# Kernel tuning notes

Measured on AMD Instinct MI355X. Metric: run time of the kernel, lower is better.

## Reference

```python
import math
import jax, jax.numpy as jnp
from jax import lax

D_MODEL = 1024
BATCH = 8
SEQ = 4096
DEPTH = 2

GRID_W = 64
CTX_LEN = 256
N_MOD = 6
EPS = 1e-6
ATTN_WIDTH = D_MODEL // 2
LRU_WIDTH = D_MODEL // 4
SGU_WIDTH = D_MODEL - ATTN_WIDTH - LRU_WIDTH
ATTN_HEADS = 4
ATTN_V_DIM = ATTN_WIDTH // ATTN_HEADS
ATTN_QK_DIM = ATTN_V_DIM // 2
ROPE_AXIS_DIM = ATTN_QK_DIM // 2
ROPE_THETA = 10000.0
Q_BLOCK = 128
LRU_HEADS = 4
LRU_BLOCK = LRU_WIDTH // LRU_HEADS
CONV_WIDTH = 4
CONV_PAD_L = 1
LRU_C = 8.0
SGU_GROUPS = 4
SGU_GROUP_DIM = SGU_WIDTH // SGU_GROUPS
CHUNK = 128
FFN_HIDDEN = -(-8 * D_MODEL // (3 * 256)) * 256
Q0 = 0
K0 = ATTN_WIDTH
V0 = 2 * ATTN_WIDTH
LX0 = 3 * ATTN_WIDTH
LG0 = LX0 + LRU_WIDTH
SU0 = LG0 + LRU_WIDTH
SV0 = SU0 + SGU_WIDTH
PROJ_WIDTH = SV0 + SGU_WIDTH


def rmsnorm(x, g):
    xf = x.astype(jnp.float32)
    y = xf * lax.rsqrt(jnp.mean(xf * xf, axis=-1, keepdims=True) + EPS)
    return (y * g).astype(x.dtype)


def modulate(h, shift, scale):
    return h * (1 + scale) + shift


def axial_rope_tables(t_len):
    rows = t_len // GRID_W
    row = jnp.repeat(jnp.arange(rows), GRID_W).astype(jnp.float32)
    col = jnp.tile(jnp.arange(GRID_W), rows).astype(jnp.float32)
    n = ROPE_AXIS_DIM // 2
    inv = ROPE_THETA ** (-jnp.arange(n, dtype=jnp.float32) / n)
    ang_r = row[:, None] * inv[None, :]
    ang_c = col[:, None] * inv[None, :]
    return (jnp.cos(ang_r), jnp.sin(ang_r), jnp.cos(ang_c), jnp.sin(ang_c))


def _rotate(x, cos, sin):
    n = x.shape[-1] // 2
    x1, x2 = x[..., :n], x[..., n:]
    cos = cos[None, :, None, :]
    sin = sin[None, :, None, :]
    return jnp.concatenate([x1 * cos - x2 * sin, x1 * sin + x2 * cos], axis=-1)


def apply_rope(x, tabs):
    cr, sr, cc, sc = tabs
    xr = _rotate(x[..., :ROPE_AXIS_DIM], cr, sr)
    xc = _rotate(x[..., ROPE_AXIS_DIM:], cc, sc)
    return jnp.concatenate([xr, xc], axis=-1).astype(x.dtype)


def diff_attention(q1, q2, k1, k2, v, lam):
    scale = ATTN_QK_DIM ** -0.5
    s1 = jnp.einsum('bqhd,bkhd->bhqk', q1, k1).astype(jnp.float32) * scale
    s2 = jnp.einsum('bqhd,bkhd->bhqk', q2, k2).astype(jnp.float32) * scale
    w = jax.nn.softmax(s1, axis=-1) - lam * jax.nn.softmax(s2, axis=-1)
    return jnp.einsum('bhqk,bkhe->bqhe', w.astype(v.dtype), v)


def attention_mixer(pl, pc, lam_q, lam_k, g_attn, lam_init, tabs, need_ctx):
    B, T = pl.shape[0], pl.shape[1]
    Tc = pc.shape[1]
    H2 = 2 * ATTN_HEADS
    ql = apply_rope(pl[..., Q0:K0].reshape(B, T, H2, ATTN_QK_DIM), tabs)
    kl = apply_rope(pl[..., K0:V0].reshape(B, T, H2, ATTN_QK_DIM), tabs)
    vl = pl[..., V0:LX0].reshape(B, T, ATTN_HEADS, ATTN_V_DIM)
    qc = pc[..., Q0:K0].reshape(B, Tc, H2, ATTN_QK_DIM)
    kc = pc[..., K0:V0].reshape(B, Tc, H2, ATTN_QK_DIM)
    vc = pc[..., V0:LX0].reshape(B, Tc, ATTN_HEADS, ATTN_V_DIM)
    lq = lam_q.astype(jnp.float32)
    lk = lam_k.astype(jnp.float32)
    lam = jnp.exp(jnp.sum(lq[0] * lk[0])) - jnp.exp(jnp.sum(lq[1] * lk[1])) + lam_init
    k1 = jnp.concatenate([kc[:, :, 0::2], kl[:, :, 0::2]], axis=1)
    k2 = jnp.concatenate([kc[:, :, 1::2], kl[:, :, 1::2]], axis=1)
    v = jnp.concatenate([vc, vl], axis=1)
    nb = T // Q_BLOCK
    qb = ql.reshape(B, nb, Q_BLOCK, H2, ATTN_QK_DIM).swapaxes(0, 1)
    ol = lax.map(lambda q: diff_attention(q[:, :, 0::2], q[:, :, 1::2], k1, k2, v, lam), qb)
    ol = ol.swapaxes(0, 1).reshape(B, T, ATTN_HEADS, ATTN_V_DIM)

    def post(o):
        o = rmsnorm(o, g_attn) * (1.0 - lam_init)
        return o.reshape(o.shape[0], o.shape[1], ATTN_WIDTH)

    yl = post(ol)
    yc = None
    if need_ctx:
        oc = diff_attention(qc[:, :, 0::2], qc[:, :, 1::2], kc[:, :, 0::2], kc[:, :, 1::2], vc, lam)
        yc = post(oc)
    return yl, yc


def short_conv(x, w, b):
    T = x.shape[1]
    xp = jnp.pad(x, ((0, 0), (CONV_PAD_L, CONV_WIDTH - 1 - CONV_PAD_L), (0, 0)))
    return sum(xp[:, k:k + T] * w[k] for k in range(CONV_WIDTH)) + b


def block_diag(x, w):
    B, T = x.shape[0], x.shape[1]
    xh = x.reshape(B, T, LRU_HEADS, LRU_BLOCK)
    return jnp.einsum('bthi,hij->bthj', xh, w).reshape(B, T, LRU_WIDTH)


def _combine(e1, e2):
    a1, b1 = e1
    a2, b2 = e2
    return a1 * a2, a2 * b1 + b2


def linear_scan(a, bt, h0, reverse):
    idx = -1 if reverse else 0
    bt = bt.at[:, idx].add(a[:, idx] * h0)
    _, h = lax.associative_scan(_combine, (a, bt), reverse=reverse, axis=1)
    return h


def rglru_direction(xc, w_a, b_a, w_x, b_x, lam, h0, reverse):
    xf = xc.astype(jnp.float32)
    r = jax.nn.sigmoid(block_diag(xf, w_a) + b_a)
    i = jax.nn.sigmoid(block_diag(xf, w_x) + b_x)
    log_a = -LRU_C * r * jax.nn.softplus(-lam)
    a = jnp.exp(log_a)
    bt = jnp.sqrt(jnp.maximum(-jnp.expm1(2.0 * log_a), 0.0)) * (i * xf)
    h = linear_scan(a, bt, h0, reverse)
    final = h[:, 0] if reverse else h[:, -1]
    return h, final


def rglru_mixer(pl, pc, conv_w, conv_b, w_a, b_a, w_x, b_x, lam, need_ctx):
    cl = short_conv(pl[..., LX0:LG0], conv_w, conv_b)
    cc = short_conv(pc[..., LX0:LG0], conv_w, conv_b)
    B = pl.shape[0]
    h0 = jnp.zeros((B, LRU_WIDTH), jnp.float32)
    hl_sum = 0
    hc_sum = 0
    for d, rev in enumerate((False, True)):
        h_c, s_c = rglru_direction(cc, w_a[d], b_a[d], w_x[d], b_x[d], lam[d], h0, rev)
        h_l, _ = rglru_direction(cl, w_a[d], b_a[d], w_x[d], b_x[d], lam[d], s_c, rev)
        hl_sum = hl_sum + h_l
        hc_sum = hc_sum + h_c
    yl = hl_sum.astype(pl.dtype) * jax.nn.gelu(pl[..., LG0:SU0])
    yc = hc_sum.astype(pc.dtype) * jax.nn.gelu(pc[..., LG0:SU0]) if need_ctx else None
    return yl, yc


def sgu_mixer(p, g, w_s, b_s):
    B, T = p.shape[0], p.shape[1]
    u = jax.nn.gelu(p[..., SU0:SV0])
    v = jax.nn.gelu(p[..., SV0:PROJ_WIDTH])
    vn = rmsnorm(v.reshape(B, T, SGU_GROUPS, SGU_GROUP_DIM), g.reshape(SGU_GROUPS, SGU_GROUP_DIM))
    vc = vn.reshape(B, T // CHUNK, CHUNK, SGU_GROUPS, SGU_GROUP_DIM)
    m = jnp.einsum('gpq,bnqgc->bnpgc', w_s, vc) + b_s.T[:, :, None]
    return u * m.reshape(B, T, SGU_WIDTH)


def swiglu(h, wg, wu, wd):
    return (jax.nn.silu(h @ wg) * (h @ wu)) @ wd


def setup_inputs(seed: int = 0) -> dict:
    key = jax.random.key(seed)
    ks = jax.random.split(key, 28)
    f32 = jnp.float32
    L = DEPTH

    def nrm(k, shape, s):
        return jax.random.normal(k, shape, f32) * s

    u = jax.random.uniform(ks[16], (L, 2, LRU_WIDTH), f32, 0.9, 0.999)
    sig = u ** (1.0 / LRU_C)
    lru_lambda = jnp.log(sig) - jnp.log1p(-sig)
    return {
        'x': nrm(ks[0], (BATCH, SEQ, D_MODEL), 1.0),
        'c': nrm(ks[1], (BATCH, D_MODEL), 1.0),
        'ctx': nrm(ks[2], (BATCH, CTX_LEN, D_MODEL), 1.0),
        'c_ctx': nrm(ks[3], (D_MODEL,), 1.0),
        'w_ada': nrm(ks[4], (L, D_MODEL, N_MOD * D_MODEL), 0.5 * D_MODEL ** -0.5),
        'b_ada': nrm(ks[5], (L, N_MOD * D_MODEL), 0.02),
        'g_norm1': 1.0 + nrm(ks[6], (L, D_MODEL), 0.02),
        'g_norm2': 1.0 + nrm(ks[7], (L, D_MODEL), 0.02),
        'w_in': nrm(ks[8], (L, D_MODEL, PROJ_WIDTH), D_MODEL ** -0.5),
        'lam_q': nrm(ks[9], (L, 2, ATTN_QK_DIM), 0.1),
        'lam_k': nrm(ks[10], (L, 2, ATTN_QK_DIM), 0.1),
        'g_attn': 1.0 + nrm(ks[11], (L, ATTN_V_DIM), 0.02),
        'conv_w': nrm(ks[12], (L, CONV_WIDTH, LRU_WIDTH), CONV_WIDTH ** -0.5),
        'conv_b': nrm(ks[13], (L, LRU_WIDTH), 0.02),
        'w_rg_a': nrm(ks[14], (L, 2, LRU_HEADS, LRU_BLOCK, LRU_BLOCK), LRU_BLOCK ** -0.5),
        'b_rg_a': nrm(ks[15], (L, 2, LRU_WIDTH), 0.02),
        'w_rg_x': nrm(ks[17], (L, 2, LRU_HEADS, LRU_BLOCK, LRU_BLOCK), LRU_BLOCK ** -0.5),
        'b_rg_x': nrm(ks[18], (L, 2, LRU_WIDTH), 0.02),
        'lru_lambda': lru_lambda,
        'g_sgu': 1.0 + nrm(ks[19], (L, SGU_WIDTH), 0.02),
        'w_spatial': nrm(ks[20], (L, SGU_GROUPS, CHUNK, CHUNK), CHUNK ** -0.5),
        'b_spatial': 1.0 + nrm(ks[21], (L, SGU_GROUPS, CHUNK), 0.02),
        'w_out': nrm(ks[22], (L, D_MODEL, D_MODEL), D_MODEL ** -0.5),
        'w_ffn_gate': nrm(ks[23], (L, D_MODEL, FFN_HIDDEN), D_MODEL ** -0.5),
        'w_ffn_up': nrm(ks[24], (L, D_MODEL, FFN_HIDDEN), D_MODEL ** -0.5),
        'w_ffn_down': nrm(ks[25], (L, FFN_HIDDEN, D_MODEL), FFN_HIDDEN ** -0.5),
        'g_final': 1.0 + nrm(ks[26], (D_MODEL,), 0.02),
    }


def reference(x, c, ctx, c_ctx, w_ada, b_ada, g_norm1, g_norm2, w_in, lam_q, lam_k, g_attn,
              conv_w, conv_b, w_rg_a, b_rg_a, w_rg_x, b_rg_x, lru_lambda, g_sgu, w_spatial,
              b_spatial, w_out, w_ffn_gate, w_ffn_up, w_ffn_down, g_final):
    S = x.shape[1]
    tabs = axial_rope_tables(S)
    xl, xc = x, ctx
    for l in range(DEPTH):
        last = l == DEPTH - 1
        lam_init = 0.8 - 0.6 * math.exp(-0.3 * l)
        mod_l = jnp.split((jax.nn.silu(c) @ w_ada[l] + b_ada[l])[:, None, :], N_MOD, axis=-1)
        mod_c = jnp.split(jax.nn.silu(c_ctx) @ w_ada[l] + b_ada[l], N_MOD, axis=-1)
        hl = modulate(rmsnorm(xl, g_norm1[l]), mod_l[0], mod_l[1])
        hc = modulate(rmsnorm(xc, g_norm1[l]), mod_c[0], mod_c[1])
        pl = hl @ w_in[l]
        pc = hc @ w_in[l]
        al, ac = attention_mixer(pl, pc, lam_q[l], lam_k[l], g_attn[l], lam_init, tabs, not last)
        rl, rc = rglru_mixer(pl, pc, conv_w[l], conv_b[l], w_rg_a[l], b_rg_a[l], w_rg_x[l],
                             b_rg_x[l], lru_lambda[l], not last)
        sl = sgu_mixer(pl, g_sgu[l], w_spatial[l], b_spatial[l])
        xl = xl + mod_l[2] * (jnp.concatenate([al, rl, sl], axis=-1) @ w_out[l])
        hl2 = modulate(rmsnorm(xl, g_norm2[l]), mod_l[3], mod_l[4])
        xl = xl + mod_l[5] * swiglu(hl2, w_ffn_gate[l], w_ffn_up[l], w_ffn_down[l])
        if not last:
            sc = sgu_mixer(pc, g_sgu[l], w_spatial[l], b_spatial[l])
            xc = xc + mod_c[2] * (jnp.concatenate([ac, rc, sc], axis=-1) @ w_out[l])
            hc2 = modulate(rmsnorm(xc, g_norm2[l]), mod_c[3], mod_c[4])
            xc = xc + mod_c[5] * swiglu(hc2, w_ffn_gate[l], w_ffn_up[l], w_ffn_down[l])
    return rmsnorm(xl, g_final)
```

## Files before the change

kernel.hip:

```cpp
#include <hip/hip_runtime.h>
#include <hip/hip_cooperative_groups.h>
#include <cstdio>
#include <cstdint>
namespace cg = cooperative_groups;

#ifndef MK_SINGLE
#define MK_SINGLE 1
#endif
#ifndef PH_MASK
#define PH_MASK 0xFFFF
#endif
#define EN(k) (((PH_MASK) >> (k)) & 1)
#ifndef PROBE_NDUP
#define PROBE_NDUP 0
#define PROBE_DUP0 0
#define PROBE_DUPSTEP 6
#endif
#ifndef PROBE_ATTREP
#define PROBE_ATTREP 1
#endif
#ifndef ATT_VAR
#define ATT_VAR 0
#endif

// ... 142 lines not shown
            PG8_WAIT_L(8); PG8_BAR; PG8_WAIT_L(0); PG8_MMA(0, 0, At, B0); PG8_BAR; PG8_SCHED;
            PG8_LDB(B1, 0, 1); PG8_STAGE(PG8_SB(0, 0), b2, voffB);
            PG8_BAR; PG8_WAIT_L(0); PG8_MMA(0, 1, At, B1); PG8_BAR;
            PG8_LDA(At, 0, 1); PG8_STAGE(PG8_SA(0, 0), a2, voffA);
            PG8_BAR; PG8_WAIT_L(0); PG8_MMA(1, 0, At, B0); PG8_BAR; PG8_SCHED;
            PG8_STAGE(PG8_SB(0, 1), b2 + hstep, voffB);
            PG8_WAIT_V(6); PG8_BAR; PG8_MMA(1, 1, At, B1); PG8_BAR;
            PG8_LDB(B0, 1, 0); PG8_SCHED; PG8_LDA(At, 1, 0); PG8_STAGE(PG8_SA(0, 1), a2 + hstep, voffA);
            PG8_WAIT_L(8); PG8_BAR; PG8_WAIT_L(0); PG8_MMA(0, 0, At, B0); PG8_BAR; PG8_SCHED;
            PG8_LDB(B1, 1, 1); PG8_STAGE(PG8_SB(1, 0), b3, voffB);
            PG8_BAR; PG8_WAIT_L(0); PG8_MMA(0, 1, At, B1); PG8_BAR;
            PG8_LDA(At, 1, 1); PG8_STAGE(PG8_SA(1, 0), a3, voffA);
            PG8_BAR; PG8_WAIT_L(0); PG8_MMA(1, 0, At, B0); PG8_BAR; PG8_SCHED;
            PG8_STAGE(PG8_SB(1, 1), b3 + hstep, voffB);
            PG8_WAIT_V(6); PG8_BAR; PG8_MMA(1, 1, At, B1); PG8_BAR;
            }
        }
        if constexpr (ALIGN_EPI) { if (wr == 0) PG8_BAR; }
        if constexpr (!Epi::AFTER_DRAIN) { E(acc, cur, wr, wc, fr, fq); S.done(cur); }
        if (!has_next) break;
#pragma unroll
        for (int a = 0; a < 2; ++a)
#pragma unroll
            for (int b = 0; b < 2; ++b)
#pragma unroll
                for (int m = 0; m < 4; ++m)
#pragma unroll
                    for (int n = 0; n < 2; ++n) acc[a][b][m][n] = (f32x4){0.f, 0.f, 0.f, 0.f};
        cur = nxt; cA = nA; cB = nB; ++ui;
        if constexpr (ALIGN_EPI) { if (wr == 1) PG8_BAR; }
    }
    PG8_WAIT_V(0);
    if constexpr (!ALIGN_EPI) { if (wr == 0) PG8_BAR; }
    PG8_BAR;
    if constexpr (Epi::AFTER_DRAIN) { E.fused(acc, cur, wr, wc, fr, fq, lds, wid, lane); S.done(cur); }
#undef PG8_SA
#undef PG8_SB
#undef PG8_STAGE
#undef PG8_LDA
#undef PG8_LDB
#undef PG8_MMA
#undef PG8_WAIT_V
#undef PG8_WAIT_L
#undef PG8_BAR
#undef PG8_SCHED
}
}
namespace pg8 {
struct Order {
    int nM, nN, nwg, G, c, skip;
    __device__ void init(int nM_, int N, int G_, int c_, int skip_) { nM = nM_; nN = N / BM; nwg = nM * nN; G = G_; c = c_; skip = skip_; }
    __device__ bool next(int i, Unit& u) const {
        const long L = (long)i * G + c; if (L >= nwg) return false;
        int wgid = (int)L; { const int q = nwg / NXCD, r = nwg % NXCD, xcd = wgid % NXCD, off = wgid / NXCD; wgid = (xcd < r ? xcd * (q + 1) : r * (q + 1) + (xcd - r) * q) + off; }
        const int nig = WGM * nN, gid = wgid / nig, fm = gid * WGM, gsz = (nM - fm) < WGM ? (nM - fm) : WGM;
        u.pm = fm + ((wgid % nig) % gsz); u.pn = (wgid % nig) / gsz;
        if (skip) u.pm = u.pm + u.pm / 16 + 1;
        return true;
    }
    __device__ __forceinline__ void a_ready(const Unit&) const {}
    __device__ __forceinline__ void done(const Unit&) const {}
};
}

using pg8::f32x4; using pg8::u32x4; using pg8::bf16_t; using pg8::bf16x8;
__device__ __forceinline__ float row_rstd(const float* rowss, size_t row) {
    const f32x4* rs = (const f32x4*)(rowss + row * 16);
    const f32x4 s4 = (rs[0] + rs[1]) + (rs[2] + rs[3]);
    return rsqrtf(((s4.x + s4.y) + (s4.z + s4.w)) * (1.f / 1024.f) + 1e-6f);
}
__device__ __forceinline__ void rows_rstd(const float* rowss, int pm, int wr, int fr, float (&rstd)[2][4]) {
#pragma unroll
    for (int ai = 0; ai < 2; ++ai)
#pragma unroll
      for (int mh = 0; mh < 2; ++mh) { f32x4 t[2][4];
#pragma unroll
        for (int m2 = 0; m2 < 2; ++m2) { const f32x4* rs = (const f32x4*)(rowss + ((size_t)pm * 256 + ai * 128 + wr * 64 + (mh * 2 + m2) * 16 + fr) * 16);
#pragma unroll
            for (int k = 0; k < 4; ++k) t[m2][k] = rs[k]; }
        asm volatile("" ::: "memory");
#pragma unroll
        for (int m2 = 0; m2 < 2; ++m2) { const f32x4 s4 = (t[m2][0] + t[m2][1]) + (t[m2][2] + t[m2][3]); rstd[ai][mh * 2 + m2] = rsqrtf(((s4.x + s4.y) + (s4.z + s4.w)) * (1.f / 1024.f) + 1e-6f); } }
}
struct EpiInProj {
    static constexpr bool PERM = false, AFTER_DRAIN = false;
    bf16_t* P; const float* rowss; const float* sW; const float* ropeC; const float* ropeS;
    __device__ __forceinline__ void operator()(const f32x4 (&acc)[2][2][4][2], const pg8::Unit& u, int wr, int wc, int fr, int fq) const {
        const int b = u.pm / 17, j17 = u.pm - b * 17; const bool ctx = (j17 == 0); const int ms = ctx ? 8 : b;
        const int colb = u.pn * 256 + wc * 32 + 4 * fq;
        const int mode = (u.pn < 4) ? (ctx ? 0 : 1) : (u.pn >= 7 ? 2 : 0);
        f32x4 bv[2][2];
#pragma unroll
        for (int bj = 0; bj < 2; ++bj)
#pragma unroll
            for (int n = 0; n < 2; ++n) bv[bj][n] = *(const f32x4*)(sW + ms * PW + colb + bj * 128 + n * 16);
#pragma unroll
        for (int ai = 0; ai < 2; ++ai) {
#pragma unroll
            for (int m = 0; m < 4; ++m) {
                const int rt = ai * 128 + wr * 64 + m * 16 + fr; const size_t row = (size_t)u.pm * 256 + rt;
                float rstd;
                { const f32x4* rs = (const f32x4*)(rowss + row * 16); const f32x4 t0 = rs[0], t1 = rs[1], t2 = rs[2], t3 = rs[3];
                  const f32x4 s4 = (t0 + t1) + (t2 + t3); rstd = rsqrtf(((s4.x + s4.y) + (s4.z + s4.w)) * (1.f / 1024.f) + 1e-6f); }
                f32x4 v[2][2];
#pragma unroll
                for (int bj = 0; bj < 2; ++bj)
#pragma unroll
                    for (int n = 0; n < 2; ++n) v[bj][n] = acc[ai][bj][m][n] * rstd + bv[bj][n];
                if (mode == 1) {
                    const int tl = (j17 - 1) * 256 + rt; const int pos = (wc & 1) ? (tl & 63) : (tl >> 6);
                    const f32x4 c4 = *(const f32x4*)(ropeC + pos * 16 + 4 * fq), s4 = *(const f32x4*)(ropeS + pos * 16 + 4 * fq);
#pragma unroll
                    for (int bj = 0; bj < 2; ++bj) { const f32x4 x1 = v[bj][0], x2 = v[bj][1]; v[bj][0] = x1 * c4 - x2 * s4; v[bj][1] = x1 * s4 + x2 * c4; }
                } else if (mode == 2) {
#pragma unroll
                    for (int bj = 0; bj < 2; ++bj)
#pragma unroll
                        for (int n = 0; n < 2; ++n) { f32x4 t = v[bj][n]; t.x = gelu_tanh(t.x); t.y = gelu_tanh(t.y); t.z = gelu_tanh(t.z); t.w = gelu_tanh(t.w); v[bj][n] = t; }
                }
                bf16_t* rp = P + row * PW + colb;
#pragma unroll
                for (int bj = 0; bj < 2; ++bj)
#pragma unroll
                    for (int n = 0; n < 2; ++n) { u32x2 w; w.x = cvtpk(v[bj][n].x, v[bj][n].y); w.y = cvtpk(v[bj][n].z, v[bj][n].w); *(u32x2*)(rp + bj * 128 + n * 16) = w; }
            }
        }
    }
};
struct EpiSwiGLU {
    static constexpr bool PERM = true, AFTER_DRAIN = false;
    bf16_t* H; const float* rowss; const float* sW;
    __device__ __forceinline__ void operator()(const f32x4 (&acc)[2][2][4][2], const pg8::Unit& u, int wr, int wc, int fr, int fq) const {
        const int b = u.pm / 17, j17 = u.pm - b * 17; const int ms = (j17 == 0) ? 8 : b;
        const int colb = wc * 32 + 8 * fq;
        f32x4 bg[2], bu[2];
#pragma unroll
        for (int n = 0; n < 2; ++n) { bg[n] = *(const f32x4*)(sW + ms * NF + u.pn * 256 + colb + 4 * n); bu[n] = *(const f32x4*)(sW + ms * NF + u.pn * 256 + 128 + colb + 4 * n); }
        float rstd_[2][4]; rows_rstd(rowss, u.pm, wr, fr, rstd_);
#pragma unroll
        for (int ai = 0; ai < 2; ++ai)
#pragma unroll
            for (int m = 0; m < 4; ++m) {
                const int rt = ai * 128 + wr * 64 + m * 16 + fr; const size_t row = (size_t)u.pm * 256 + rt;
                const float rstd = rstd_[ai][m];
                f32x4 hm[2];
#pragma unroll
                for (int n = 0; n < 2; ++n) { const f32x4 g = acc[ai][0][m][n] * rstd + bg[n], up = acc[ai][1][m][n] * rstd + bu[n];
                    hm[n].x = silu_f(g.x) * up.x; hm[n].y = silu_f(g.y) * up.y; hm[n].z = silu_f(g.z) * up.z; hm[n].w = silu_f(g.w) * up.w; }
                u32x4 w; w.x = cvtpk(hm[0].x, hm[0].y); w.y = cvtpk(hm[0].z, hm[0].w); w.z = cvtpk(hm[1].x, hm[1].y); w.w = cvtpk(hm[1].z, hm[1].w);
                *(u32x4*)(H + row * FH + u.pn * 128 + colb) = w;
            }
    }
};
template <int MODE> struct EpiRes {
    static constexpr bool PERM = true, AFTER_DRAIN = false;
    const float* xin_lat; const float* xin_ctx; float* xo_lat; float* xo_ctx;
    const float* gate; const float* gp; const float* scp;
    const float* gn; const float* scn; bf16_t* A; float* rowss; int write_a; int xbf;
    __device__ __forceinline__ void operator()(const f32x4 (&acc)[2][2][4][2], const pg8::Unit& u, int wr, int wc, int fr, int fq) const {
        const int b = u.pm / 17, j17 = u.pm - b * 17; const bool ctx = (j17 == 0); const int ms = ctx ? 8 : b;
        const float* xi = ctx ? xin_ctx + (size_t)b * CTXL * DM : xin_lat + ((size_t)b * SEQ + (size_t)(j17 - 1) * 256) * DM;
        float* xo = ctx ? xo_ctx + (size_t)b * CTXL * DM : xo_lat + ((size_t)b * SEQ + (size_t)(j17 - 1) * 256) * DM;
        const int colb = u.pn * 256 + wc * 32 + 8 * fq;
        float ss[2][4];
#pragma unroll
        for (int ai = 0; ai < 2; ++ai)
#pragma unroll
            for (int m = 0; m < 4; ++m) ss[ai][m] = 0.f;
#pragma unroll
        for (int bj = 0; bj < 2; ++bj) {
            const int col = colb + bj * 128;
            f32x4 gv[2], fc[2], rf[2];
#pragma unroll
            for (int n = 0; n < 2; ++n) { gv[n] = *(const f32x4*)(gate + ms * NMOD + col + 4 * n);
                if (write_a) fc[n] = *(const f32x4*)(gn + col + 4 * n) * (*(const f32x4*)(scn + ms * NMOD + col + 4 * n) + 1.f); else fc[n] = (f32x4){0.f, 0.f, 0.f, 0.f};
                if (MODE == 1) { const f32x4 f = *(const f32x4*)(gp + col + 4 * n) * (*(const f32x4*)(scp + ms * NMOD + col + 4 * n) + 1.f);
                    rf[n].x = __builtin_amdgcn_rcpf(f.x); rf[n].y = __builtin_amdgcn_rcpf(f.y); rf[n].z = __builtin_amdgcn_rcpf(f.z); rf[n].w = __builtin_amdgcn_rcpf(f.w); } }
#pragma unroll
            for (int ai = 0; ai < 2; ++ai) {
                f32x4 xl[4][2];
#pragma unroll
                for (int m = 0; m < 4; ++m) { const int rt = ai * 128 + wr * 64 + m * 16 + fr;
                    if (MODE == 0) { const unsigned xo4 = ((unsigned)rt * DM + (unsigned)col) * 4u;
#pragma unroll
                        for (int n = 0; n < 2; ++n) xl[m][n] = *(const f32x4*)((const char*)xi + (xo4 + 16u * n)); }
                    else { const u32x4 w = *(const u32x4*)((const char*)A + (((unsigned)u.pm * 256u + (unsigned)rt) * DM + (unsigned)col) * 2u);
                        xl[m][0] = (f32x4){bflo(w.x), bfhi(w.x), bflo(w.y), bfhi(w.y)} * rf[0]; xl[m][1] = (f32x4){bflo(w.z), bfhi(w.z), bflo(w.w), bfhi(w.w)} * rf[1]; } }
                asm volatile("" ::: "memory");
#pragma unroll
                for (int m = 0; m < 4; ++m) {
                    const int rt = ai * 128 + wr * 64 + m * 16 + fr;
                    const unsigned xo4 = ((unsigned)rt * DM + (unsigned)col) * 4u;
                    f32x4 xv[2];
#pragma unroll
                    for (int n = 0; n < 2; ++n) { xv[n] = xl[m][n] + gv[n] * acc[ai][bj][m][n];
                        if (MODE == 1 && !xbf) *(f32x4*)((char*)xo + (xo4 + 16u * n)) = xv[n];
                        ss[ai][m] += (xv[n].x * xv[n].x + xv[n].y * xv[n].y) + (xv[n].z * xv[n].z + xv[n].w * xv[n].w); }
                    if (MODE == 1 && xbf) { u32x4 w; w.x = cvtpk(xv[0].x, xv[0].y); w.y = cvtpk(xv[0].z, xv[0].w); w.z = cvtpk(xv[1].x, xv[1].y); w.w = cvtpk(xv[1].z, xv[1].w);
                        *(u32x4*)((char*)xo + ((unsigned)rt * (DM * 4u) + (unsigned)col * 2u)) = w; }
                    if (write_a) { const f32x4 a0 = xv[0] * fc[0], a1 = xv[1] * fc[1];
                        u32x4 w; w.x = cvtpk(a0.x, a0.y); w.y = cvtpk(a0.z, a0.w); w.z = cvtpk(a1.x, a1.y); w.w = cvtpk(a1.z, a1.w);
                        *(u32x4*)((char*)A + (((unsigned)u.pm * 256u + (unsigned)rt) * DM + (unsigned)col) * 2u) = w; }
                }
            }
        }
#pragma unroll
        for (int ai = 0; ai < 2; ++ai)
#pragma unroll
            for (int m = 0; m < 4; ++m) { float s = ss[ai][m]; s += __shfl_xor(s, 16); s += __shfl_xor(s, 32);
                if (fq == 0) rowss[((size_t)u.pm * 256 + ai * 128 + wr * 64 + m * 16 + fr) * 16 + u.pn * 4 + wc] = s; }
    }
};
namespace att {
using s16x4 = __attribute__((ext_vector_type(4))) short;
using f32x16 = __attribute__((ext_vector_type(16))) float;
constexpr int SHM_V = 16384, SHM_K = 8192, OFF_V = 0, OFF_K = 32768, OFF_WS = 49152, OFF_ST = 51200, LDS_TOTAL = OFF_ST + 65536;
constexpr float SCALE = 0.125f, THR = 8.f;
#define KSWZ(row, colB) ((row) * 128 + ((colB) ^ (((row) & 7) << 4)))
#define SBAR() __builtin_amdgcn_sched_barrier(0)
__device__ __forceinline__ int crow(int r, int hi) { return (r & 3) + 8 * (r >> 2) + 4 * hi; }
__device__ __forceinline__ void partialSM(f32x16& p0, f32x16& p1, float& m_reg, float& mn, float& alpha) {
  constexpr float C = SCALE * 1.4426950408889634f;
  float pmax = p0[0];
#pragma unroll
  for (int r = 1; r < 16; ++r) pmax = fmaxf(pmax, p0[r]);
#pragma unroll
  for (int r = 0; r < 16; ++r) pmax = fmaxf(pmax, p1[r]);
  { auto rr = __builtin_amdgcn_permlane32_swap(__float_as_uint(pmax), __float_as_uint(pmax), false, false);
    pmax = fmaxf(__uint_as_float(rr[0]), __uint_as_float(rr[1])); }
  if (__builtin_expect(__all(pmax - m_reg <= THR / SCALE), 1)) { mn = m_reg; alpha = 1.f; }
  else { mn = fmaxf(m_reg, pmax); alpha = __builtin_amdgcn_exp2f((m_reg - mn) * C); m_reg = mn; }
  const float mnC = -mn * C;
#pragma unroll
  for (int r = 0; r < 16; ++r) p0[r] = fmaf(p0[r], C, mnC);
#pragma unroll
  for (int r = 0; r < 16; ++r) p1[r] = fmaf(p1[r], C, mnC);
#pragma unroll
  for (int r = 0; r < 16; ++r) p0[r] = __builtin_amdgcn_exp2f(p0[r]);
}
__device__ __forceinline__ void finishSM(f32x16& p0, f32x16& p1, float alpha, float& l_reg, bf16x8& pa0, bf16x8& pa1, bf16x8& pa2, bf16x8& pa3) {
#pragma unroll
  for (int r = 0; r < 16; ++r) p1[r] = __builtin_amdgcn_exp2f(p1[r]);
  float ps = 0;
#pragma unroll
  for (int r = 0; r < 16; ++r) ps += p0[r];
#pragma unroll
  for (int r = 0; r < 16; ++r) ps += p1[r];
  { auto rr = __builtin_amdgcn_permlane32_swap(__float_as_uint(ps), __float_as_uint(ps), false, false);
    ps = __uint_as_float(rr[0]) + __uint_as_float(rr[1]); }
  l_reg = l_reg * alpha + ps;
#define PK4(P, BASE, OUT) do { unsigned a0 = cvtpk(P[BASE + 0], P[BASE + 1]), a1 = cvtpk(P[BASE + 2], P[BASE + 3]);   \
    unsigned b0 = cvtpk(P[BASE + 4], P[BASE + 5]), b1 = cvtpk(P[BASE + 6], P[BASE + 7]);                              \
    auto r0 = __builtin_amdgcn_permlane32_swap(a0, b0, false, false); auto r1 = __builtin_amdgcn_permlane32_swap(a1, b1, false, false); \
    u32x4 w = {r0[0], r1[0], r0[1], r1[1]}; OUT = *reinterpret_cast<bf16x8*>(&w); } while (0)
  PK4(p0, 0, pa0); PK4(p0, 8, pa1); PK4(p1, 0, pa2); PK4(p1, 8, pa3);
#undef PK4
}
__device__ __forceinline__ void qkt(f32x16& p0, f32x16& p1, const char* Ks, const bf16x8* qr, int r32, int hi) {
  p0 = f32x16{}; p1 = f32x16{};
#pragma unroll
  for (int d0 = 0; d0 < 4; ++d0) { const int cb = d0 * 32 + hi * 16;
    const bf16x8 b0 = *reinterpret_cast<const bf16x8*>(Ks + KSWZ(r32, cb));
    const bf16x8 b1 = *reinterpret_cast<const bf16x8*>(Ks + KSWZ(32 + r32, cb));
    p0 = __builtin_amdgcn_mfma_f32_32x32x16_bf16(b0, qr[d0], p0, 0, 0, 0);
    p1 = __builtin_amdgcn_mfma_f32_32x32x16_bf16(b1, qr[d0], p1, 0, 0, 0); }
}
__device__ __forceinline__ int v_st(int k, int c) { const int kk = (k & ~0xC) | ((k & 4) << 1) | ((k & 8) >> 1); return ((kk >> 3) * 4 + (c >> 5)) * 512 + ((kk & 7) * 32 + (c & 31)) * 2; }
__device__ __forceinline__ int v_rd_base(int lane) { return ((lane & 3) << 3) | (((lane >> 2) & 3) << 6) | (((lane >> 4) & 1) << 5) | (((lane >> 5) & 1) << 8); }
constexpr int v_rd_off(int d0, int ks, int half) { return d0 * 512 + ks * 4096 + half * 2048; }
template <int OFF> __device__ __forceinline__ s16x4 tr_read(int vb) {
  s16x4 r; asm volatile("ds_read_b64_tr_b16 %0, %1 offset:%2" : "=&v"(r) : "v"(vb), "i"(OFF) : "memory"); return r;
}
template <int KS> __device__ __forceinline__ void pv_ks(f32x16* o, int vb, bf16x8 pa) {
  const s16x4 l0 = tr_read<v_rd_off(0, KS, 0)>(vb), h0 = tr_read<v_rd_off(0, KS, 1)>(vb), l1 = tr_read<v_rd_off(1, KS, 0)>(vb), h1 = tr_read<v_rd_off(1, KS, 1)>(vb);
  const s16x4 l2 = tr_read<v_rd_off(2, KS, 0)>(vb), h2 = tr_read<v_rd_off(2, KS, 1)>(vb), l3 = tr_read<v_rd_off(3, KS, 0)>(vb), h3 = tr_read<v_rd_off(3, KS, 1)>(vb);
  asm volatile("s_waitcnt lgkmcnt(0)" ::: "memory"); SBAR();
#define PK(L, H) (bf16x8){L[0], L[1], L[2], L[3], H[0], H[1], H[2], H[3]}
  o[0] = __builtin_amdgcn_mfma_f32_32x32x16_bf16(pa, PK(l0, h0), o[0], 0, 0, 0);
  o[1] = __builtin_amdgcn_mfma_f32_32x32x16_bf16(pa, PK(l1, h1), o[1], 0, 0, 0);
  o[2] = __builtin_amdgcn_mfma_f32_32x32x16_bf16(pa, PK(l2, h2), o[2], 0, 0, 0);
  o[3] = __builtin_amdgcn_mfma_f32_32x32x16_bf16(pa, PK(l3, h3), o[3], 0, 0, 0);
#undef PK
}
__device__ __forceinline__ void pv_d0(f32x16* o, int vb, bf16x8 pa0, bf16x8 pa1, bf16x8 pa2, bf16x8 pa3) {
  pv_ks<0>(o, vb, pa0); pv_ks<1>(o, vb, pa1); pv_ks<2>(o, vb, pa2); pv_ks<3>(o, vb, pa3);
}
__device__ __forceinline__ void attn_unit(char* lds, const bf16_t* __restrict__ P, bf16_t* __restrict__ Y, int b, int h, int qb, float lam, const float* __restrict__ gattn, float oscale) {
  int tid_ = threadIdx.x; asm volatile("" : "+v"(tid_));
  const int tid = tid_, wid = tid >> 6, lane = tid & 63, r32 = lane & 31, hi = lane >> 5;
  const unsigned rowb = (unsigned)b * TB, q0 = rowb + (unsigned)qb * 256;
  const int seq = (qb == 0) ? CTXL : TB, NT = seq / 64;
  char* V_lds = lds + OFF_V; char* K_lds = lds + OFF_K;
  float* ws = (float*)(lds + OFF_WS) + wid * 64; float* li_l = ws; float* al_l = ws + 32;
  unsigned* stash = (unsigned*)(lds + OFF_ST) + wid * 2048;
  const int sr = tid >> 4, sc = (tid & 15) * 8, vst0 = v_st(sr, sc), vst1 = v_st(32 + sr, sc);
  const int kr = tid >> 3, kc = (tid & 7) * 8, kst = KSWZ(kr, kc * 2);
  const int vb0 = (int)(uintptr_t)V_lds + v_rd_base(lane);
  const char* Pc = (const char*)P;
  const unsigned voff = ((rowb + sr) * PW + V0c + h * 128 + sc) * 2u;
#pragma unroll 1
  for (int map = 0; map < 2; ++map) {
    const unsigned qoff = ((q0 + wid * 32 + r32) * PW + Q0c + h * 128 + map * 64 + hi * 8) * 2u;
    const unsigned koff = ((rowb + kr) * PW + K0c + h * 128 + map * 64 + kc) * 2u;
    bf16x8 qr[4];
#pragma unroll
    for (int d0 = 0; d0 < 4; ++d0) qr[d0] = *reinterpret_cast<const bf16x8*>(Pc + (qoff + d0 * 32));
    float m_reg = -1e30f, l_reg = 0; f32x16 o[4] = {};
    struct { bf16x8 vs0, vs1, ks; } sr_[1];
#define SLOAD(i, k0) do { const unsigned ko_ = (unsigned)(k0) * (PW * 2u); sr_[i].vs0 = *reinterpret_cast<const bf16x8*>(Pc + (voff + ko_)); sr_[i].vs1 = *reinterpret_cast<const bf16x8*>(Pc + (voff + ko_ + 32u * PW * 2u)); \
    sr_[i].ks = *reinterpret_cast<const bf16x8*>(Pc + (koff + ko_)); } while (0)
#define SWRITE(bf, i) do { *(bf16x8*)(V_lds + (bf) * SHM_V + vst0) = sr_[i].vs0; *(bf16x8*)(V_lds + (bf) * SHM_V + vst1) = sr_[i].vs1; \
    *(bf16x8*)(K_lds + (bf) * SHM_K + kst) = sr_[i].ks; } while (0)
#define SWAIT() asm volatile("s_waitcnt vmcnt(0)" ::: "memory")
#define RESC(a) do { if (__any((a) < 1.f)) { if (hi == 0) al_l[r32] = (a); asm volatile("s_waitcnt lgkmcnt(0)" ::: "memory"); \
    _Pragma("unroll") for (int d = 0; d < 4; ++d) _Pragma("unroll") for (int r = 0; r < 16; ++r) o[d][r] *= al_l[crow(r, hi)]; } } while (0)
    f32x16 pA0, pA1, pB0, pB1; float mnA, mnB, alA, alB; bf16x8 pa0, pa1, pa2, pa3;
    constexpr int SE = 0, SO = 0;
    SLOAD(SE, 0); asm volatile("s_waitcnt vmcnt(0)" ::: "memory"); SWRITE(0, SE); __syncthreads();
    qkt(pA0, pA1, K_lds, qr, r32, hi); partialSM(pA0, pA1, m_reg, mnA, alA);
    SLOAD(SO, 64);
    SWAIT(); SWRITE(1, SO); __syncthreads();
    for (int j = 1; j + 1 < NT; j += 2) {
      SBAR(); qkt(pB0, pB1, K_lds + SHM_K, qr, r32, hi);
      finishSM(pA0, pA1, alA, l_reg, pa0, pa1, pa2, pa3); SBAR();
      SLOAD(SO, (j + 1) * 64); SBAR();
      pv_d0(o, vb0, pa0, pa1, pa2, pa3); partialSM(pB0, pB1, m_reg, mnB, alB);
      __syncthreads(); SWAIT(); SWRITE(0, SE);
      RESC(alB); __syncthreads();
      SBAR(); qkt(pA0, pA1, K_lds, qr, r32, hi);
      finishSM(pB0, pB1, alB, l_reg, pa0, pa1, pa2, pa3); SBAR();
      SLOAD(SE, (j + 2) * 64); SBAR();
      pv_d0(o, vb0 + SHM_V, pa0, pa1, pa2, pa3); partialSM(pA0, pA1, m_reg, mnA, alA);
      __syncthreads(); SWAIT(); SWRITE(1, SO);
      RESC(alA); __syncthreads();
    }
    SBAR(); qkt(pB0, pB1, K_lds + SHM_K, qr, r32, hi);
    finishSM(pA0, pA1, alA, l_reg, pa0, pa1, pa2, pa3); SBAR();
    pv_d0(o, vb0, pa0, pa1, pa2, pa3); partialSM(pB0, pB1, m_reg, mnB, alB);
    __syncthreads(); RESC(alB);
    finishSM(pB0, pB1, alB, l_reg, pa0, pa1, pa2, pa3); SBAR();
    pv_d0(o, vb0 + SHM_V, pa0, pa1, pa2, pa3);
    if (hi == 0) li_l[r32] = l_reg; asm volatile("s_waitcnt lgkmcnt(0)" ::: "memory");
    if (map == 0) {
#pragma unroll
      for (int r = 0; r < 16; ++r) { const float rl = __builtin_amdgcn_rcpf(li_l[crow(r, hi)]);
        stash[(r * 2 + 0) * 64 + lane] = cvtpk(o[0][r] * rl, o[1][r] * rl); stash[(r * 2 + 1) * 64 + lane] = cvtpk(o[2][r] * rl, o[3][r] * rl); SBAR(); }
    } else if (ATT_VAR != 1) {
      char* Yc = (char*)Y; const unsigned yoff = ((q0 + wid * 32) * DM + h * 128 + r32) * 2u;
      float gv[4];
#pragma unroll
      for (int d0 = 0; d0 < 4; ++d0) gv[d0] = gattn[d0 * 32 + r32] * oscale;
// ... 279 lines not shown
__device__ __forceinline__ void xcd_barrier(const XcdBarrier& b) {
    asm volatile("s_waitcnt vmcnt(0)" ::: "memory");
    __syncthreads();
    if (threadIdx.x == 0) {
        unsigned* bar = b.bar;
        __builtin_amdgcn_s_waitcnt(0);
        unsigned nloc = b.st[0], nx = b.st[1];
        if (nloc == 0u) { xcd_barrier_complete(bar, b.x, nloc, nx); b.st[0] = nloc; b.st[1] = nx; }
        const unsigned old = xb_add(&bar[XB_XSUB(b.x)], 1u);
        const unsigned gen = old / nloc;
        if (old + 1u == (gen + 1u) * nloc) {
            __builtin_amdgcn_fence(__ATOMIC_RELEASE, "agent");
            asm volatile("s_waitcnt vmcnt(0)" ::: "memory");
            const unsigned og = xb_add(&bar[XB_TOP], 1u);
            const unsigned tg = og / nx;
            if (og + 1u == (tg + 1u) * nx) xb_add(&bar[XB_TOPGEN], 1u);
            else XB_SPIN(xb_ld(&bar[XB_TOPGEN]) == tg, bar);
            __builtin_amdgcn_fence(__ATOMIC_ACQUIRE, "agent");
            xb_add(&bar[XB_XGEN(b.x)], 1u);
            asm volatile("s_waitcnt vmcnt(0)" ::: "memory");
        } else {
            XB_SPIN(xb_ld(&bar[XB_XGEN(b.x)]) == gen, bar);
            __builtin_amdgcn_fence(__ATOMIC_ACQUIRE, "agent");
            asm volatile("s_waitcnt vmcnt(0)" ::: "memory");
        }
    }
    __syncthreads();
}
typedef __attribute__((address_space(1))) unsigned char g_u8;
__device__ __forceinline__ unsigned char* lau(unsigned char* p) { asm volatile("" : "+s"(p)); return (unsigned char*)(g_u8*)p; }
constexpr int NPHASE = 15;
constexpr int LDS_BYTES = 147456;
struct Args { const float* in[27]; float* out; unsigned char* ws; int ph_lo, ph_hi; };
__global__ void __launch_bounds__(512, 2) hybrid_fwd(Args args) {
    extern __shared__ __attribute__((aligned(16))) unsigned char lds_raw[];
    char* lds = (char*)lds_raw;
    LAS unsigned char* ldsl = (LAS unsigned char*)lds_raw;
    const int tid = threadIdx.x, wave = __builtin_amdgcn_readfirstlane(tid >> 6);
#define LANE_LOCAL int lane_ = threadIdx.x; asm volatile("" : "+v"(lane_)); const int lane = lane_ & 63;
    const int G = gridDim.x, bx = blockIdx.x, vcu = (G % 8 == 0) ? (bx % 8) * (G / 8) + bx / 8 : bx;
    unsigned char* ws = args.ws;
    const float* const* in = args.in;
#define mods ((float*)(ws + WS_MODS))
#define shwin ((float*)(ws + WS_SHWIN))
#define shwf ((float*)(ws + WS_SHWF))
#define ropeC ((float*)(ws + WS_ROPE))
#define ropeS ((float*)(ws + WS_ROPE + 4096))
#define c8 ((float*)(ws + WS_C8))
#define lamv ((float*)(ws + WS_LAM))
#define rowss ((float*)(ws + WS_ROWSS))
#define lrus ((float*)(ws + WS_LRUS))
#define xc ((float*)(ws + WS_XC))
#define AP ((bf16_t*)(ws + WS_AP))
#define Pb ((bf16_t*)(ws + WS_P))
#define Yb ((bf16_t*)(ws + WS_Y))
#define HM ((bf16_t*)(ws + WS_HMID))
#define WSP ((bf16_t*)(ws + WS_WSP))
#define WRG ((bf16_t*)(ws + WS_WRG))
    const int lo = args.ph_lo, hi_ = args.ph_hi;
    volatile LAS unsigned* MISC = (volatile LAS unsigned*)(ldsl + LDS_BYTES - 64);
    if (tid < 16) MISC[tid] = 0u;
    __syncthreads();
    XcdBarrier bar; bar.bar = (unsigned*)(ws + WS_CTL); bar.x = 0; bar.st = nullptr;
    if (hi_ - lo > 1) bar = xcd_barrier_post((unsigned*)(ws + WS_CTL), MISC);
#define IN(k) (lo <= (k) && (k) < hi_)
#define SEAM(k) do { if (IN(k) && IN((k) + 1)) { if ((k) == 0) cg::this_grid().sync(); else xcd_barrier(bar); } } while (0)

    if (EN(0) && IN(0)) {
        { LANE_LOCAL LAS float* scr = (LAS float*)(ldsl + wave * 16384);
          const int gw = vcu * 8 + wave, NGW = G * 8;
          constexpr int I_IN = 16 * 80, I_OUT = 16 * 32, I_G = 16 * 88, I_D = 44 * 32, I_L = I_IN + I_OUT + 2 * I_G + I_D;
          for (int it = gw; it < NLAYER * I_L; it += NGW) {
              const int l = it / I_L; int r = it - l * I_L;
              if (r < I_IN) { transpose_item(in[8] + (size_t)l * DM * PW, DM, PW, (bf16_t*)(ws + WS_WIN + l * SZ_WIN), 32 * (r % 80), scr, r / 80, r % 80, lane); continue; } r -= I_IN;
              if (r < I_OUT) { transpose_item(in[22] + (size_t)l * DM * DM, DM, DM, (bf16_t*)(ws + WS_WOUT + l * SZ_WOUT), 32 * (r % 32), scr, r / 32, r % 32, lane); continue; } r -= I_OUT;
              if (r < 2 * I_G) { const int up = r >= I_G; if (up) r -= I_G; const int nb = r % 88, n0 = 32 * nb;
                  transpose_item(in[up ? 24 : 23] + (size_t)l * DM * FH, DM, FH, (bf16_t*)(ws + WS_WFFN + l * SZ_WFFN), (n0 / 128) * 256 + (n0 % 128) + (up ? 128 : 0), scr, r / 88, nb, lane); continue; } r -= 2 * I_G;
              transpose_item(in[25] + (size_t)l * FH * DM, FH, DM, (bf16_t*)(ws + WS_WDN + l * SZ_WDN), 32 * (r % 32), scr, r / 32, r % 32, lane);
          }
        }
        { const int gt = vcu * 512 + tid, NT = G * 512;
          for (int i = gt; i < 131072; i += NT) WSP[i] = f2bf(in[20][i]);
          for (int i = gt; i < 131072; i += NT) { const int ii = i & 63, j = (i >> 6) & 63, h = (i >> 12) & 3, d = (i >> 14) & 1, mat = (i >> 15) & 1, l = i >> 16;
              WRG[i] = f2bf(in[mat ? 16 : 14][((((size_t)l * 2 + d) * 4 + h) * 64 + ii) * 64 + j]); }
          if (gt < 1024) { const int pos = gt >> 4, j = gt & 15; const float inv = powf(10000.f, -(float)j / 16.f); const float ang = (float)pos * inv; ropeC[gt] = cosf(ang); ropeS[gt] = sinf(ang);
              const float lv = in[18][gt]; c8[gt] = 8.f * log1pf(expf(-lv)); }
          if (gt < NLAYER) { float s0 = 0.f, s1 = 0.f; for (int k = 0; k < 64; ++k) { s0 += in[9][(gt * 2 + 0) * 64 + k] * in[10][(gt * 2 + 0) * 64 + k]; s1 += in[9][(gt * 2 + 1) * 64 + k] * in[10][(gt * 2 + 1) * 64 + k]; }
              lamv[gt] = expf(s0) - expf(s1) + (0.8f - 0.6f * expf(-0.3f * (float)gt)); }
        }
        __syncthreads();
        { LAS float* a_lds = (LAS float*)ldsl; LAS float* red = (LAS float*)(ldsl + 36864);
          for (int i = tid; i < NMS * 1024; i += 512) { const int ms = i >> 10, k = i & 1023; const float v = (ms < 8) ? in[1][ms * 1024 + k] : in[3][k]; a_lds[i] = silu_f(v); }
          __syncthreads();
          for (int it = vcu; it < NLAYER * 96; it += G) { const int l = it / 96, n0 = (it % 96) * 64;
              gemv_item(a_lds, red, in[4] + (size_t)l * DM * NMOD, NMOD, n0, mods + (size_t)l * NMS * NMOD, NMOD, n0, in[5] + (size_t)l * NMOD); }
        }
    }
    SEAM(0);
    if (EN(1) && IN(1)) {
        { LAS float* a_lds = (LAS float*)ldsl; LAS float* red = (LAS float*)(ldsl + 36864);
          for (int it = vcu; it < NLAYER * 128; it += G) { const int l = it / 128, r = it % 128; const int soff = (r < 40) ? 0 : 3 * DM;
              __syncthreads();
              for (int i = tid; i < NMS * 1024; i += 512) a_lds[i] = mods[((size_t)l * NMS + (i >> 10)) * NMOD + soff + (i & 1023)];
              __syncthreads();
              if (r < 40) gemv_item(a_lds, red, in[8] + (size_t)l * DM * PW, PW, r * 64, shwin + (size_t)l * NMS * PW, PW, r * 64, nullptr);
              else { const int up = r >= 84, nb = (r - 40) % 44, n0 = nb * 64;
                  gemv_item(a_lds, red, in[up ? 24 : 23] + (size_t)l * DM * FH, FH, n0, shwf + (size_t)l * NMS * NF, NF, (n0 / 128) * 256 + (n0 % 128) + (up ? 128 : 0), nullptr); } }
        }
        { LANE_LOCAL const int gw = vcu * 8 + wave, NGW = G * 8;
          for (int m = gw; m < MROWS; m += NGW) { const int b = m / TB, t = m - b * TB; const bool ctx = t < CTXL; const int ms = ctx ? 8 : b;
              const float* xr = ctx ? in[2] + ((size_t)b * CTXL + t) * DM : in[0] + ((size_t)b * SEQ + (t - CTXL)) * DM;
              f32x4 v[4]; float s = 0.f;
#pragma unroll
              for (int j = 0; j < 4; ++j) { v[j] = ((const f32x4*)xr)[lane + 64 * j]; s += (v[j].x * v[j].x + v[j].y * v[j].y) + (v[j].z * v[j].z + v[j].w * v[j].w); }
              s = wave_sum(s);
#pragma unroll
              for (int j = 0; j < 4; ++j) { const int col = 4 * lane + 256 * j; const f32x4 g = *(const f32x4*)(in[6] + col), sc = *(const f32x4*)(mods + (size_t)ms * NMOD + DM + col);
                  const f32x4 a = v[j] * g * (sc + 1.f); u32x2 w; w.x = cvtpk(a.x, a.y); w.y = cvtpk(a.z, a.w); *(u32x2*)(AP + (size_t)m * DM + col) = w; }
              if (lane < 16) rowss[(size_t)m * 16 + lane] = (lane == 0) ? s : 0.f; }
        }
    }
    SEAM(1);
#pragma unroll 1
    for (int l = 0; l < NLAYER; ++l) {
        const int pb = 2 + 6 * l; const bool last = (l == NLAYER - 1);
        const float* modl = mods + (size_t)l * NMS * NMOD;
        if (EN(2) && IN(pb)) {
            pg8::Gemm g{AP, (const bf16_t*)(ws + WS_WIN + l * SZ_WIN), MROWS, PW, DM}; pg8::Order S; S.init(MROWS / 256, PW, G, bx, 0);
            EpiInProj E{Pb, rowss, shwin + (size_t)l * NMS * PW, ropeC, ropeS};
            pg8::gemm_phase<EpiInProj, pg8::Order, true, true>(ldsl, g, S, E);
        }
        SEAM(pb);
        if (IN(pb + 1)) {
            if (EN(3)) for (int u = vcu; u < NB * NCHUNK; u += G)
                lru::lru_unit<false>(lds, Pb, Yb, u / NCHUNK, u % NCHUNK, in[12] + l * 1024, in[13] + l * 256, WRG + (size_t)l * 65536, in[15] + l * 512, in[17] + l * 512, c8 + l * 512, lrus);
            if (EN(4)) for (int u = G - 1 - vcu; u < NB * NCHUNK; u += G) { const int c = u % NCHUNK; if (last && c < 2) continue;
                sgu::sgu_unit(lds, Pb, Yb, u / NCHUNK, c, WSP + (size_t)l * 65536, in[19] + l * 256, in[21] + l * 512); }
            const float lam = lamv[l], li = 0.8f - 0.6f * __expf(-0.3f * (float)l);
            if (EN(5)) { const int nu = last ? NB * 4 * 16 : NB * 4 * 17;
#pragma unroll 1
                for (int rep_ = 0; rep_ < PROBE_ATTREP; ++rep_)
                for (int u = vcu; u < nu; u += G) { int bh, qb; if (u < NB * 4 * 16) { bh = u >> 4; qb = (u & 15) + 1; } else { bh = u - NB * 4 * 16; qb = 0; }
                    att::attn_unit(lds, Pb, Yb, bh >> 2, bh & 3, qb, lam, in[11] + l * 128, 1.f - li); } }
        }
        SEAM(pb + 1);
        if (EN(6) && IN(pb + 2)) {
            const int nu2 = last ? NB * 32 : NB * NCHUNK;
            for (int u = vcu; u < nu2; u += G) { const int b_ = last ? (u >> 5) : u / NCHUNK, c = last ? 2 + (u & 31) : u % NCHUNK;
                lru::lru_unit<true>(lds, Pb, Yb, b_, c, in[12] + l * 1024, in[13] + l * 256, WRG + (size_t)l * 65536, in[15] + l * 512, in[17] + l * 512, c8 + l * 512, lrus); }
        }
        SEAM(pb + 2);
        if (EN(7) && IN(pb + 3)) {
            pg8::Gemm g{Yb, (const bf16_t*)(ws + WS_WOUT + l * SZ_WOUT), MROWS, DM, DM}; pg8::Order S; S.init(last ? 128 : 136, DM, G, bx, last ? 1 : 0);
            EpiRes<0> E{l == 0 ? in[0] : args.out, l == 0 ? in[2] : xc, args.out, xc, modl + 2 * DM, nullptr, nullptr, in[7] + l * DM, modl + 4 * DM, AP, rowss, 1, 0};
            pg8::gemm_phase<EpiRes<0>, pg8::Order, true, true>(ldsl, g, S, E);
        }
        SEAM(pb + 3);
        if (EN(8) && IN(pb + 4)) {
            pg8::Gemm g{AP, (const bf16_t*)(ws + WS_WFFN + l * SZ_WFFN), MROWS, NF, DM}; pg8::Order S; S.init(last ? 128 : 136, NF, G, bx, last ? 1 : 0);
            EpiSwiGLU E{HM, rowss, shwf + (size_t)l * NMS * NF};
            pg8::gemm_phase<EpiSwiGLU, pg8::Order, true, true>(ldsl, g, S, E);
        }
        SEAM(pb + 4);
        if (EN(9) && IN(pb + 5)) {
            pg8::Gemm g{HM, (const bf16_t*)(ws + WS_WDN + l * SZ_WDN), MROWS, DM, FH}; pg8::Order S; S.init(last ? 128 : 136, DM, G, bx, last ? 1 : 0);
            const int ln = last ? l : l + 1;
            EpiRes<1> E{args.out, xc, args.out, xc, modl + 5 * DM, in[7] + l * DM, modl + 4 * DM, in[6] + ln * DM, mods + (size_t)ln * NMS * NMOD + DM, AP, rowss, last ? 0 : 1, last ? 1 : 0};
            pg8::gemm_phase<EpiRes<1>, pg8::Order, true, true>(ldsl, g, S, E);
        }
        SEAM(pb + 5);
    }
    if (EN(10) && IN(14)) {
        LANE_LOCAL const int gw = vcu * 8 + wave, NGW = G * 8;
        for (int m = gw; m < NB * SEQ; m += NGW) { const int b = m / SEQ, t = m - b * SEQ; const size_t row = (size_t)b * TB + CTXL + t;
            const float rstd = row_rstd(rowss, row); f32x4* xr = (f32x4*)(args.out + (size_t)m * DM);
            u32x2 w[4];
#pragma unroll
            for (int j = 0; j < 4; ++j) w[j] = ((const u32x2*)xr)[lane + 64 * j];
            asm volatile("s_waitcnt vmcnt(0)" ::: "memory");
#pragma unroll
            for (int j = 0; j < 4; ++j) { const f32x4 g = *(const f32x4*)(in[26] + 4 * lane + 256 * j);
                const f32x4 xv = (f32x4){bflo(w[j].x), bfhi(w[j].x), bflo(w[j].y), bfhi(w[j].y)}; xr[lane + 64 * j] = xv * rstd * g; } }
    }
#undef IN
#undef SEAM
#undef mods
#undef shwin
#undef shwf
#undef ropeC
#undef ropeS
#undef c8
#undef lamv
#undef rowss
#undef lrus
#undef xc
#undef AP
#undef Pb
#undef Yb
#undef HM
#undef WSP
#undef WRG
}

extern "C" void kernel_launch(void* const* d_in, const int* in_sizes, int n_in, void* d_out, int out_size, void* d_ws, size_t ws_size, hipStream_t stream) {
    static int grid = 0;
    if (grid == 0) {
        if (n_in != 27 || out_size != NB * SEQ * DM || ws_size < WS_TOTAL) { fprintf(stderr, "kernel_launch: unexpected shapes (n_in %d out %d ws %zu need %zu)\n", n_in, out_size, ws_size, (size_t)WS_END); grid = -1; return; }
        int dev = 0, cus = 0, per_cu = 0;
        (void)hipGetDevice(&dev); (void)hipDeviceGetAttribute(&cus, hipDeviceAttributeMultiprocessorCount, dev);
        if (hipFuncSetAttribute((const void*)hybrid_fwd, hipFuncAttributeMaxDynamicSharedMemorySize, LDS_BYTES) != hipSuccess) { fprintf(stderr, "kernel_launch: hipFuncSetAttribute failed\n"); grid = -1; return; }
        (void)hipOccupancyMaxActiveBlocksPerMultiprocessor(&per_cu, (const void*)hybrid_fwd, 512, LDS_BYTES);
        if (per_cu < 1) { fprintf(stderr, "kernel_launch: occupancy query says %d blocks per CU\n", per_cu); per_cu = 1; }
        (void)hipGetLastError();
        grid = cus;
    }
    if (grid < 0) return;
    if (hipMemsetAsync((char*)d_ws + WS_CTL, 0, WS_CTL_BYTES, stream) != hipSuccess) { fprintf(stderr, "kernel_launch: memset failed\n"); return; }
    Args a{};
    for (int i = 0; i < 27; ++i) a.in[i] = (const float*)d_in[i];
    a.out = (float*)d_out; a.ws = (unsigned char*)d_ws;
#if MK_SINGLE
    a.ph_lo = 0; a.ph_hi = NPHASE;
    { void* kargs[] = {&a}; hipError_t e = hipLaunchCooperativeKernel((const void*)hybrid_fwd, dim3(grid), dim3(512), kargs, LDS_BYTES, stream);
      if (e != hipSuccess) fprintf(stderr, "cooperative launch failed: %s (grid %d)\n", hipGetErrorString(e), grid); }
#else
    for (int pp = 0; pp < NPHASE + PROBE_NDUP; ++pp) { const int p = pp < NPHASE ? pp : PROBE_DUP0 + (pp - NPHASE) * PROBE_DUPSTEP; a.ph_lo = p; a.ph_hi = p + 1;
        void* kargs[] = {&a}; hipError_t e = hipLaunchCooperativeKernel((const void*)hybrid_fwd, dim3(grid), dim3(512), kargs, LDS_BYTES, stream);
        if (e != hipSuccess) { fprintf(stderr, "cooperative launch %d failed: %s (grid %d)\n", p, hipGetErrorString(e), grid); break; } }
#endif
}
```

Measured before the change: 3.341 ms.

## Reconstruct residual stream from bf16 normalized activations instead of fp32 buffer

The residual epilogue is no longer templated on mode. For layer-1 out-projection it rebuilds the residual input from the bf16 A buffer divided by the norm scale, instead of reading an fp32 residual. The FFN-down epilogue for the non-last layer no longer stores the fp32 residual (xo/xc writes are dropped). This cuts fp32 residual reads and writes in the memory-bound epilogues. The cost is precision, because the residual is carried in bf16 and recovered through a reciprocal, and the dropped template specialisation adds runtime branches.

New measurement: 3.318 ms. No clear change (-0.7%).

```diff
diff --git a/kernel.hip b/kernel.hip
--- a/kernel.hip
+++ b/kernel.hip
@@ -318,15 +318,15 @@
             }
     }
 };
-template <int MODE> struct EpiRes {
+struct EpiRes {
     static constexpr bool PERM = true, AFTER_DRAIN = false;
-    const float* xin_lat; const float* xin_ctx; float* xo_lat; float* xo_ctx;
+    const float* xin_lat; const float* xin_ctx; float* xo_lat; int xsrc;
     const float* gate; const float* gp; const float* scp;
     const float* gn; const float* scn; bf16_t* A; float* rowss; int write_a; int xbf;
     __device__ __forceinline__ void operator()(const f32x4 (&acc)[2][2][4][2], const pg8::Unit& u, int wr, int wc, int fr, int fq) const {
         const int b = u.pm / 17, j17 = u.pm - b * 17; const bool ctx = (j17 == 0); const int ms = ctx ? 8 : b;
         const float* xi = ctx ? xin_ctx + (size_t)b * CTXL * DM : xin_lat + ((size_t)b * SEQ + (size_t)(j17 - 1) * 256) * DM;
-        float* xo = ctx ? xo_ctx + (size_t)b * CTXL * DM : xo_lat + ((size_t)b * SEQ + (size_t)(j17 - 1) * 256) * DM;
+        float* xo = xo_lat + ((size_t)b * SEQ + (size_t)(j17 - 1) * 256) * DM;
         const int colb = u.pn * 256 + wc * 32 + 8 * fq;
         float ss[2][4];
 #pragma unroll
@@ -340,29 +340,33 @@
 #pragma unroll
             for (int n = 0; n < 2; ++n) { gv[n] = *(const f32x4*)(gate + ms * NMOD + col + 4 * n);
                 if (write_a) fc[n] = *(const f32x4*)(gn + col + 4 * n) * (*(const f32x4*)(scn + ms * NMOD + col + 4 * n) + 1.f); else fc[n] = (f32x4){0.f, 0.f, 0.f, 0.f};
-                if (MODE == 1) { const f32x4 f = *(const f32x4*)(gp + col + 4 * n) * (*(const f32x4*)(scp + ms * NMOD + col + 4 * n) + 1.f);
-                    rf[n].x = __builtin_amdgcn_rcpf(f.x); rf[n].y = __builtin_amdgcn_rcpf(f.y); rf[n].z = __builtin_amdgcn_rcpf(f.z); rf[n].w = __builtin_amdgcn_rcpf(f.w); } }
+                if (xsrc) { const f32x4 f = *(const f32x4*)(gp + col + 4 * n) * (*(const f32x4*)(scp + ms * NMOD + col + 4 * n) + 1.f);
+                    rf[n].x = __builtin_amdgcn_rcpf(f.x); rf[n].y = __builtin_amdgcn_rcpf(f.y); rf[n].z = __builtin_amdgcn_rcpf(f.z); rf[n].w = __builtin_amdgcn_rcpf(f.w); }
+                else rf[n] = (f32x4){0.f, 0.f, 0.f, 0.f}; }
 #pragma unroll
             for (int ai = 0; ai < 2; ++ai) {
                 f32x4 xl[4][2];
-#pragma unroll
-                for (int m = 0; m < 4; ++m) { const int rt = ai * 128 + wr * 64 + m * 16 + fr;
-                    if (MODE == 0) { const unsigned xo4 = ((unsigned)rt * DM + (unsigned)col) * 4u;
+                if (!xsrc) {
+#pragma unroll
+                    for (int m = 0; m < 4; ++m) { const unsigned xo4 = ((unsigned)(ai * 128 + wr * 64 + m * 16 + fr) * DM + (unsigned)col) * 4u;
 #pragma unroll
                         for (int n = 0; n < 2; ++n) xl[m][n] = *(const f32x4*)((const char*)xi + (xo4 + 16u * n)); }
-                    else { const u32x4 w = *(const u32x4*)((const char*)A + (((unsigned)u.pm * 256u + (unsigned)rt) * DM + (unsigned)col) * 2u);
-                        xl[m][0] = (f32x4){bflo(w.x), bfhi(w.x), bflo(w.y), bfhi(w.y)} * rf[0]; xl[m][1] = (f32x4){bflo(w.z), bfhi(w.z), bflo(w.w), bfhi(w.w)} * rf[1]; } }
+                } else {
+                    u32x4 w[4];
+#pragma unroll
+                    for (int m = 0; m < 4; ++m) w[m] = *(const u32x4*)((const char*)A + (((unsigned)u.pm * 256u + (unsigned)(ai * 128 + wr * 64 + m * 16 + fr)) * DM + (unsigned)col) * 2u);
+#pragma unroll
+                    for (int m = 0; m < 4; ++m) { xl[m][0] = (f32x4){bflo(w[m].x), bfhi(w[m].x), bflo(w[m].y), bfhi(w[m].y)} * rf[0]; xl[m][1] = (f32x4){bflo(w[m].z), bfhi(w[m].z), bflo(w[m].w), bfhi(w[m].w)} * rf[1]; }
+                }
                 asm volatile("" ::: "memory");
 #pragma unroll
                 for (int m = 0; m < 4; ++m) {
                     const int rt = ai * 128 + wr * 64 + m * 16 + fr;
-                    const unsigned xo4 = ((unsigned)rt * DM + (unsigned)col) * 4u;
                     f32x4 xv[2];
 #pragma unroll
                     for (int n = 0; n < 2; ++n) { xv[n] = xl[m][n] + gv[n] * acc[ai][bj][m][n];
-                        if (MODE == 1 && !xbf) *(f32x4*)((char*)xo + (xo4 + 16u * n)) = xv[n];
                         ss[ai][m] += (xv[n].x * xv[n].x + xv[n].y * xv[n].y) + (xv[n].z * xv[n].z + xv[n].w * xv[n].w); }
-                    if (MODE == 1 && xbf) { u32x4 w; w.x = cvtpk(xv[0].x, xv[0].y); w.y = cvtpk(xv[0].z, xv[0].w); w.z = cvtpk(xv[1].x, xv[1].y); w.w = cvtpk(xv[1].z, xv[1].w);
+                    if (xbf) { u32x4 w; w.x = cvtpk(xv[0].x, xv[0].y); w.y = cvtpk(xv[0].z, xv[0].w); w.z = cvtpk(xv[1].x, xv[1].y); w.w = cvtpk(xv[1].z, xv[1].w);
                         *(u32x4*)((char*)xo + ((unsigned)rt * (DM * 4u) + (unsigned)col * 2u)) = w; }
                     if (write_a) { const f32x4 a0 = xv[0] * fc[0], a1 = xv[1] * fc[1];
                         u32x4 w; w.x = cvtpk(a0.x, a0.y); w.y = cvtpk(a0.z, a0.w); w.z = cvtpk(a1.x, a1.y); w.w = cvtpk(a1.z, a1.w);
@@ -948,8 +952,8 @@
         SEAM(pb + 2);
         if (EN(7) && IN(pb + 3)) {
             pg8::Gemm g{Yb, (const bf16_t*)(ws + WS_WOUT + l * SZ_WOUT), MROWS, DM, DM}; pg8::Order S; S.init(last ? 128 : 136, DM, G, bx, last ? 1 : 0);
-            EpiRes<0> E{l == 0 ? in[0] : args.out, l == 0 ? in[2] : xc, args.out, xc, modl + 2 * DM, nullptr, nullptr, in[7] + l * DM, modl + 4 * DM, AP, rowss, 1, 0};
-            pg8::gemm_phase<EpiRes<0>, pg8::Order, true, true>(ldsl, g, S, E);
+            EpiRes E{in[0], in[2], args.out, l == 0 ? 0 : 1, modl + 2 * DM, in[6] + l * DM, modl + DM, in[7] + l * DM, modl + 4 * DM, AP, rowss, 1, 0};
+            pg8::gemm_phase<EpiRes, pg8::Order, true, true>(ldsl, g, S, E);
         }
         SEAM(pb + 3);
         if (EN(8) && IN(pb + 4)) {
@@ -961,8 +965,8 @@
         if (EN(9) && IN(pb + 5)) {
             pg8::Gemm g{HM, (const bf16_t*)(ws + WS_WDN + l * SZ_WDN), MROWS, DM, FH}; pg8::Order S; S.init(last ? 128 : 136, DM, G, bx, last ? 1 : 0);
             const int ln = last ? l : l + 1;
-            EpiRes<1> E{args.out, xc, args.out, xc, modl + 5 * DM, in[7] + l * DM, modl + 4 * DM, in[6] + ln * DM, mods + (size_t)ln * NMS * NMOD + DM, AP, rowss, last ? 0 : 1, last ? 1 : 0};
-            pg8::gemm_phase<EpiRes<1>, pg8::Order, true, true>(ldsl, g, S, E);
+            EpiRes E{in[0], in[2], args.out, 1, modl + 5 * DM, in[7] + l * DM, modl + 4 * DM, in[6] + ln * DM, mods + (size_t)ln * NMS * NMOD + DM, AP, rowss, last ? 0 : 1, last ? 1 : 0};
+            pg8::gemm_phase<EpiRes, pg8::Order, true, true>(ldsl, g, S, E);
         }
         SEAM(pb + 5);
     }
```
